# Kernel optimization log

Measured on AMD Instinct MI355X. Metric: run time of the kernel, lower is better.

Reference implementation:

```python
"""Two-layer interleaved hybrid trunk for a chunk-causal streaming encoder.

Layer i uses token mixer (i mod 2): 0 -> differential attention (Diff-Transformer),
1 -> DSA sparse attention (lightning indexer + top-k gathered keys). Every layer is
pre-RMSNorm token mixer + residual, then pre-RMSNorm squared-ReLU MLP + residual.
All softmax mixers use QK-norm and partial rotary (first quarter of each head dim,
theta=500000). Mixing is chunk-causal with chunks of 64 frames.

Inputs:  x (BATCH, SEQ, D_MODEL) float32, positions (BATCH, SEQ) int32, parameters
         stacked per mixer type (leading dim = number of layers using that mixer).
Output:  (BATCH, SEQ, D_MODEL)
"""
import math
import jax, jax.numpy as jnp
from jax import lax

D_MODEL = 1024
BATCH = 2
SEQ = 8192
DEPTH = 2

CHUNK = 64
Q_BLOCK = 128
ROPE_THETA = 500000.0
ROPE_FRACTION = 4
NORM_EPS = 1e-6
N_MIXERS = 2
DIFF_HEAD_DIM = 64
DIFF_HEADS = D_MODEL // (2 * DIFF_HEAD_DIM)
DIFF_V_DIM = 2 * DIFF_HEAD_DIM
DSA_HEAD_DIM = 64
DSA_HEADS = D_MODEL // DSA_HEAD_DIM
DSA_Q_RANK = D_MODEL // 4
IDX_HEADS = 8
IDX_DIM = 64
TOPK_MAX = 256
D_FF = 4 * D_MODEL

N_DIFF_LAYERS = (DEPTH + 1) // 2
N_DSA_LAYERS = DEPTH // 2


def rms_norm(x, g=None):
    xf = x.astype(jnp.float32)
    y = xf * lax.rsqrt(jnp.mean(xf * xf, axis=-1, keepdims=True) + NORM_EPS)
    if g is not None:
        y = y * g.astype(jnp.float32)
    return y.astype(x.dtype)


def rope_tables(positions, head_dim):
    rot = head_dim // ROPE_FRACTION
    inv = ROPE_THETA ** (-jnp.arange(0, rot, 2, dtype=jnp.float32) / rot)
    ang = positions.astype(jnp.float32)[..., None] * inv
    return jnp.cos(ang)[:, :, None, :], jnp.sin(ang)[:, :, None, :]


def apply_partial_rope(x, cos, sin):
    half = cos.shape[-1]
    rot = 2 * half
    x1 = x[..., :half].astype(jnp.float32)
    x2 = x[..., half:rot].astype(jnp.float32)
    r = jnp.concatenate([x1 * cos - x2 * sin, x2 * cos + x1 * sin], axis=-1).astype(x.dtype)
    return jnp.concatenate([r, x[..., rot:]], axis=-1)


def diff_attention(h, w_in, q_g, k_g, lam_q1, lam_k1, lam_q2, lam_k2, subln_g, w_out,
                   cos, sin, lam_init):
    B, S, _ = h.shape
    H, d = DIFF_HEADS, DIFF_HEAD_DIM
    proj = h @ w_in
    q, k, v = jnp.split(proj, [2 * H * d, 4 * H * d], axis=-1)
    q = apply_partial_rope(rms_norm(q.reshape(B, S, 2 * H, d), q_g), cos, sin) * (d ** -0.5)
    k = apply_partial_rope(rms_norm(k.reshape(B, S, 2 * H, d), k_g), cos, sin)
    q = q.reshape(B, S, H, 2, d)
    k = k.reshape(B, S, H, 2, d)
    v = v.reshape(B, S, H, DIFF_V_DIM)
    lam = (jnp.exp(jnp.sum(lam_q1.astype(jnp.float32) * lam_k1.astype(jnp.float32)))
           - jnp.exp(jnp.sum(lam_q2.astype(jnp.float32) * lam_k2.astype(jnp.float32)))
           + lam_init)
    n_blocks = S // Q_BLOCK
    key_chunk = jnp.arange(S) // CHUNK
    q_blocks = q.reshape(B, n_blocks, Q_BLOCK, H, 2, d).swapaxes(0, 1)

    def block(args):
        qb, start = args
        q_chunk = (start + jnp.arange(Q_BLOCK)) // CHUNK
        mask = key_chunk[None, :] <= q_chunk[:, None]
        s = jnp.einsum('bqhcd,bkhcd->bhcqk', qb, k).astype(jnp.float32)
        p = jax.nn.softmax(jnp.where(mask, s, -jnp.inf), axis=-1)
        a = p[:, :, 0] - lam * p[:, :, 1]
        return jnp.einsum('bhqk,bkhe->bqhe', a.astype(v.dtype), v)

    o = lax.map(block, (q_blocks, jnp.arange(n_blocks) * Q_BLOCK))
    o = o.swapaxes(0, 1).reshape(B, S, H, DIFF_V_DIM)
    o = rms_norm(o, subln_g) * (1.0 - lam_init)
    return o.reshape(B, S, H * DIFF_V_DIM) @ w_out


def dsa_attention(h, w_in, cq_g, w_uq, w_uq_idx, q_g, k_g, w_out, cos, sin):
    B, S, _ = h.shape
    H, d, R, HI, DI = DSA_HEADS, DSA_HEAD_DIM, DSA_Q_RANK, IDX_HEADS, IDX_DIM
    proj = h @ w_in
    c_q, k, v, k_idx, w_idx = jnp.split(
        proj, [R, R + H * d, R + 2 * H * d, R + 2 * H * d + DI], axis=-1)
    c_q = rms_norm(c_q, cq_g)
    q = (c_q @ w_uq).reshape(B, S, H, d)
    q_idx = apply_partial_rope((c_q @ w_uq_idx).reshape(B, S, HI, DI), cos, sin)
    k_idx = apply_partial_rope(rms_norm(k_idx)[:, :, None, :], cos, sin)[:, :, 0]
    w_idx = w_idx * ((HI ** -0.5) * (DI ** -0.5))
    q = apply_partial_rope(rms_norm(q, q_g), cos, sin) * (d ** -0.5)
    k = apply_partial_rope(rms_norm(k.reshape(B, S, H, d), k_g), cos, sin)
    v = v.reshape(B, S, H, d)
    topk = min(TOPK_MAX, S // 4)
    n_blocks = S // Q_BLOCK
    key_chunk = jnp.arange(S) // CHUNK
    qb_all = q.reshape(B, n_blocks, Q_BLOCK, H, d).swapaxes(0, 1)
    qib_all = q_idx.reshape(B, n_blocks, Q_BLOCK, HI, DI).swapaxes(0, 1)
    wb_all = w_idx.reshape(B, n_blocks, Q_BLOCK, HI).swapaxes(0, 1)
    gather = jax.vmap(lambda arr, ids: arr[ids])

    def block(args):
        qb, qib, wb, start = args
        q_chunk = (start + jnp.arange(Q_BLOCK)) // CHUNK
        mask = key_chunk[None, :] <= q_chunk[:, None]
        dots = jnp.einsum('bqhe,bke->bqhk', qib, k_idx).astype(jnp.float32)
        score = jnp.einsum('bqh,bqhk->bqk', wb.astype(jnp.float32), jax.nn.relu(dots))
        score = jnp.where(mask, score, -jnp.inf)
        vals, idx = lax.top_k(score, topk)
        valid = jnp.isfinite(vals)
        kg = gather(k, idx)
        vg = gather(v, idx)
        s = jnp.einsum('bqhd,bqkhd->bhqk', qb, kg).astype(jnp.float32)
        p = jax.nn.softmax(jnp.where(valid[:, None], s, -jnp.inf), axis=-1)
        return jnp.einsum('bhqk,bqkhd->bqhd', p.astype(vg.dtype), vg)

    o = lax.map(block, (qb_all, qib_all, wb_all, jnp.arange(n_blocks) * Q_BLOCK))
    o = o.swapaxes(0, 1).reshape(B, S, H * d)
    return o @ w_out


def sq_relu_mlp(h, w1, w2):
    u = jax.nn.relu(h @ w1)
    return (u * u) @ w2


def setup_inputs(seed: int = 0) -> dict:
    key = jax.random.key(seed)
    ks = iter(jax.random.split(key, 32))
    D = D_MODEL

    def nrm(shape, scale):
        return jax.random.normal(next(ks), shape, jnp.float32) * scale

    def gain(shape):
        return 1.0 + nrm(shape, 0.02)

    nA, nB = N_DIFF_LAYERS, N_DSA_LAYERS
    dsa_in = DSA_Q_RANK + 2 * DSA_HEADS * DSA_HEAD_DIM + IDX_DIM + IDX_HEADS
    x = nrm((BATCH, SEQ, D), 1.0)
    offset = jax.random.randint(next(ks), (BATCH, 1), 0, 4096, dtype=jnp.int32)
    positions = (offset + jnp.arange(SEQ, dtype=jnp.int32)[None, :]).astype(jnp.int32)
    return {
        "x": x,
        "positions": positions,
        "norm_mix": gain((DEPTH, D)),
        "norm_mlp": gain((DEPTH, D)),
        "mlp_w1": nrm((DEPTH, D, D_FF), D ** -0.5),
        "mlp_w2": nrm((DEPTH, D_FF, D), D_FF ** -0.5),
        "diff_w_in": nrm((nA, D, 6 * DIFF_HEADS * DIFF_HEAD_DIM), D ** -0.5),
        "diff_q_norm": gain((nA, DIFF_HEAD_DIM)),
        "diff_k_norm": gain((nA, DIFF_HEAD_DIM)),
        "diff_lam_q1": nrm((nA, DIFF_HEAD_DIM), 0.1),
        "diff_lam_k1": nrm((nA, DIFF_HEAD_DIM), 0.1),
        "diff_lam_q2": nrm((nA, DIFF_HEAD_DIM), 0.1),
        "diff_lam_k2": nrm((nA, DIFF_HEAD_DIM), 0.1),
        "diff_subln": gain((nA, DIFF_V_DIM)),
        "diff_w_out": nrm((nA, DIFF_HEADS * DIFF_V_DIM, D), (DIFF_HEADS * DIFF_V_DIM) ** -0.5),
        "dsa_w_in": nrm((nB, D, dsa_in), D ** -0.5),
        "dsa_cq_norm": gain((nB, DSA_Q_RANK)),
        "dsa_w_uq": nrm((nB, DSA_Q_RANK, DSA_HEADS * DSA_HEAD_DIM), DSA_Q_RANK ** -0.5),
        "dsa_w_uq_idx": nrm((nB, DSA_Q_RANK, IDX_HEADS * IDX_DIM), DSA_Q_RANK ** -0.5),
        "dsa_q_norm": gain((nB, DSA_HEAD_DIM)),
        "dsa_k_norm": gain((nB, DSA_HEAD_DIM)),
        "dsa_w_out": nrm((nB, DSA_HEADS * DSA_HEAD_DIM, D), (DSA_HEADS * DSA_HEAD_DIM) ** -0.5),
    }


def reference(x, positions, norm_mix, norm_mlp, mlp_w1, mlp_w2,
              diff_w_in, diff_q_norm, diff_k_norm, diff_lam_q1, diff_lam_k1,
              diff_lam_q2, diff_lam_k2, diff_subln, diff_w_out,
              dsa_w_in, dsa_cq_norm, dsa_w_uq, dsa_w_uq_idx, dsa_q_norm, dsa_k_norm,
              dsa_w_out):
    cos, sin = rope_tables(positions, DIFF_HEAD_DIM)
    for i in range(DEPTH):
        h = rms_norm(x, norm_mix[i])
        j = i // N_MIXERS
        if i % N_MIXERS == 0:
            lam_init = 0.8 - 0.6 * math.exp(-0.3 * i)
            mix = diff_attention(h, diff_w_in[j], diff_q_norm[j], diff_k_norm[j],
                                 diff_lam_q1[j], diff_lam_k1[j], diff_lam_q2[j],
                                 diff_lam_k2[j], diff_subln[j], diff_w_out[j],
                                 cos, sin, lam_init)
        else:
            mix = dsa_attention(h, dsa_w_in[j], dsa_cq_norm[j], dsa_w_uq[j],
                                dsa_w_uq_idx[j], dsa_q_norm[j], dsa_k_norm[j],
                                dsa_w_out[j], cos, sin)
        x = x + mix
        x = x + sq_relu_mlp(rms_norm(x, norm_mlp[i]), mlp_w1[i], mlp_w2[i])
    return x
```

## Files before the change

kernel.hip:

```cpp
#include <hip/hip_runtime.h>
#include <stdint.h>
#include <math.h>
#include <stdio.h>
#ifndef PROBE_PHASE
#define PROBE_PHASE (-1)
#endif
#define LAS __attribute__((address_space(3)))
#define GAS __attribute__((address_space(1)))
typedef unsigned short bf16_t;
typedef short bf16x8 __attribute__((ext_vector_type(8)));
typedef float f32x4 __attribute__((ext_vector_type(4)));
typedef float f32x16 __attribute__((ext_vector_type(16)));
typedef unsigned u32x4 __attribute__((ext_vector_type(4)));
typedef unsigned u32x2 __attribute__((ext_vector_type(2)));

constexpr int BATCH = 2, SEQ = 8192, DM = 1024, DFF = 4096, TOK = BATCH * SEQ;
constexpr float EPS = 1e-6f;
constexpr float LOG2E = 1.4426950408889634f;
constexpr int NIN1 = 2376, NIN1P = 2560;
constexpr size_t MiB = 1u << 20;
constexpr size_t WS_XB = 0, WS_Q = 32 * MiB, WS_K = 64 * MiB, WS_V = 96 * MiB, WS_U = 32 * MiB;
constexpr size_t WS_CQ = 160 * MiB, WS_QI = 168 * MiB, WS_KI = 184 * MiB, WS_MASK = 186 * MiB;
constexpr size_t WS_CS = 204 * MiB, WS_MISC = 205 * MiB, WS_PART = 206 * MiB, WS_CQP = 207 * MiB, WS_WIDX = 207 * MiB + 256 * 1024;
constexpr size_t WS_QIN = WS_MISC + 512 * 1024;
// ... 83 lines not shown
    const char* cA = (const char*)g.A + (size_t)cur.pm * tstep; const char* cB = (const char*)g.Bt + (size_t)cur.pn * tstep;
    S.a_ready(cur);
    if constexpr (SP2) {
        PG8_STAGE(PG8_SB(0, 0), cB, voffB); PG8_STAGE(PG8_SB(0, 1), cB + hstep, voffB); PG8_STAGE(PG8_SA(0, 0), cA, voffA); PG8_STAGE(PG8_SA(0, 1), cA + hstep, voffA);
        if (wr == 1) PG8_BAR;
        PG8_WAIT_V(2); PG8_BAR;
        PG8_STAGE(PG8_SB(1, 0), cB + kstep, voffB); PG8_STAGE(PG8_SA(1, 0), cA + kstep, voffA); PG8_STAGE(PG8_SB(1, 1), cB + hstep + kstep, voffB);
        PG8_WAIT_V(6); PG8_BAR;
    } else {
        PG8_STAGE(PG8_SB(0, 0), cB, voffB); PG8_STAGE(PG8_SA(0, 0), cA, voffA); PG8_STAGE(PG8_SB(0, 1), cB + hstep, voffB); PG8_STAGE(PG8_SA(0, 1), cA + hstep, voffA);
        if (wr == 1) PG8_BAR;
        PG8_WAIT_V(4); PG8_BAR;
        PG8_STAGE(PG8_SB(1, 0), cB + kstep, voffB); PG8_STAGE(PG8_SA(1, 0), cA + kstep, voffA); PG8_STAGE(PG8_SB(1, 1), cB + hstep + kstep, voffB);
        PG8_WAIT_V(6); PG8_BAR;
    }
    for (;;) {
        const bool has_next = S.next(ui + 1, nxt);
        const char* nA = has_next ? (const char*)g.A + (size_t)nxt.pm * tstep : cA; const char* nB = has_next ? (const char*)g.Bt + (size_t)nxt.pn * tstep : cB;
        for (int t = 0; t < nt; t += 2) {
            const bool last = (t == nt - 2);
            const char* a1 = cA + (size_t)(t + 1) * kstep;
            const char* a2 = last ? nA : cA + (size_t)(t + 2) * kstep; const char* b2 = last ? nB : cB + (size_t)(t + 2) * kstep;
            const char* a3 = a2 + kstep; const char* b3 = b2 + kstep;
            if (last && has_next) S.a_ready(nxt);
            if constexpr (SP2) {
            PG8_LDB(B0, 0, 0); PG8_LDB(B1, 0, 1); PG8_SCHED; PG8_LDA(At, 0, 0); PG8_STAGE(PG8_SA(1, 1), a1 + hstep, voffA);
            PG8_WAIT_V(8); PG8_WAIT_L(0); PG8_BAR; PG8_MMA(0, 0, At, B0); PG8_MMA(0, 1, At, B1); PG8_BAR; PG8_SCHED;
            PG8_LDA(At, 0, 1); PG8_STAGE(PG8_SB(0, 0), b2, voffB); PG8_STAGE(PG8_SB(0, 1), b2 + hstep, voffB); PG8_STAGE(PG8_SA(0, 0), a2, voffA);
            PG8_WAIT_V(8); PG8_WAIT_L(0); PG8_BAR; PG8_MMA(1, 0, At, B0); PG8_MMA(1, 1, At, B1); PG8_BAR; PG8_SCHED;
            PG8_LDB(B0, 1, 0); PG8_LDB(B1, 1, 1); PG8_SCHED; PG8_LDA(At, 1, 0); PG8_STAGE(PG8_SA(0, 1), a2 + hstep, voffA);
            PG8_WAIT_V(8); PG8_WAIT_L(0); PG8_BAR; PG8_MMA(0, 0, At, B0); PG8_MMA(0, 1, At, B1); PG8_BAR; PG8_SCHED;
            PG8_LDA(At, 1, 1); PG8_STAGE(PG8_SB(1, 0), b3, voffB); PG8_STAGE(PG8_SB(1, 1), b3 + hstep, voffB); PG8_STAGE(PG8_SA(1, 0), a3, voffA);
            PG8_WAIT_V(8); PG8_WAIT_L(0); PG8_BAR; PG8_MMA(1, 0, At, B0); PG8_MMA(1, 1, At, B1); PG8_BAR; PG8_SCHED;
            } else {
            PG8_LDB(B0, 0, 0); PG8_SCHED; PG8_LDA(At, 0, 0); PG8_STAGE(PG8_SA(1, 1), a1 + hstep, voffA);
            PG8_WAIT_L(8); PG8_BAR; PG8_WAIT_L(0); PG8_MMA(0, 0, At, B0); PG8_BAR; PG8_SCHED;
            PG8_LDB(B1, 0, 1); PG8_STAGE(PG8_SB(0, 0), b2, voffB);
            PG8_BAR; PG8_WAIT_L(0); PG8_MMA(0, 1, At, B1); PG8_BAR;
            PG8_LDA(At, 0, 1); PG8_STAGE(PG8_SA(0, 0), a2, voffA);
            PG8_BAR; PG8_WAIT_L(0); PG8_MMA(1, 0, At, B0); PG8_BAR; PG8_SCHED;
            PG8_STAGE(PG8_SB(0, 1), b2 + hstep, voffB);
            PG8_WAIT_V(6); PG8_BAR; PG8_MMA(1, 1, At, B1); PG8_BAR;
            PG8_LDB(B0, 1, 0); PG8_SCHED; PG8_LDA(At, 1, 0); PG8_STAGE(PG8_SA(0, 1), a2 + hstep, voffA);
            PG8_WAIT_L(8); PG8_BAR; PG8_WAIT_L(0); PG8_MMA(0, 0, At, B0); PG8_BAR; PG8_SCHED;
            PG8_LDB(B1, 1, 1); PG8_STAGE(PG8_SB(1, 0), b3, voffB);
            PG8_BAR; PG8_WAIT_L(0); PG8_MMA(0, 1, At, B1); PG8_BAR;
            PG8_LDA(At, 1, 1); PG8_STAGE(PG8_SA(1, 0), a3, voffA);
            PG8_BAR; PG8_WAIT_L(0); PG8_MMA(1, 0, At, B0); PG8_BAR; PG8_SCHED;
            PG8_STAGE(PG8_SB(1, 1), b3 + hstep, voffB);
            PG8_WAIT_V(6); PG8_BAR; PG8_MMA(1, 1, At, B1); PG8_BAR;
            }
        }
        if constexpr (ALIGN_EPI) { if (wr == 0) PG8_BAR; }
        if constexpr (!Epi::AFTER_DRAIN) { E(acc, cur, wr, wc, fr, fq); S.done(cur); }
        if (!has_next) break;
#pragma unroll
        for (int a = 0; a < 2; ++a)
#pragma unroll
            for (int b = 0; b < 2; ++b)
#pragma unroll
                for (int m = 0; m < 4; ++m)
#pragma unroll
                    for (int n = 0; n < 2; ++n) acc[a][b][m][n] = (f32x4){0.f, 0.f, 0.f, 0.f};
        cur = nxt; cA = nA; cB = nB; ++ui;
        if constexpr (ALIGN_EPI) { if (wr == 1) PG8_BAR; }
    }
    PG8_WAIT_V(0);
    if constexpr (!ALIGN_EPI) { if (wr == 0) PG8_BAR; }
    PG8_BAR;
    if constexpr (Epi::AFTER_DRAIN) { E.fused(acc, cur, wr, wc, fr, fq, lds, wid, lane); S.done(cur); }
#undef PG8_SA
#undef PG8_SB
#undef PG8_STAGE
#undef PG8_LDA
#undef PG8_LDB
#undef PG8_MMA
#undef PG8_WAIT_V
#undef PG8_WAIT_L
#undef PG8_BAR
#undef PG8_SCHED
}
}
typedef f32x4 acc_t[2][2][4][2];

__device__ __forceinline__ float rstd_from_parts16(const float* __restrict__ part, int row) {
    const f32x4* p = (const f32x4*)(part + (size_t)row * 16);
    const f32x4 a = p[0], b = p[1], c = p[2], d = p[3];
    const float s = ((a[0] + a[1]) + (a[2] + a[3])) + ((b[0] + b[1]) + (b[2] + b[3])) + ((c[0] + c[1]) + (c[2] + c[3])) + ((d[0] + d[1]) + (d[2] + d[3]));
    return 1.0f / sqrtf(s * (1.0f / 1024.0f) + EPS);
}
constexpr int EPI_TBL_OFF = 131072;
__device__ __forceinline__ void fill_rstd16(LAS float* T, const float* __restrict__ part, int pm, int wr, int lane) {
    const float r0 = rstd_from_parts16(part, pm * 256 + wr * 64 + lane), r1 = rstd_from_parts16(part, pm * 256 + 128 + wr * 64 + lane);
    T[lane] = r0; T[64 + lane] = r1;
}
__device__ __forceinline__ float quad_sum(float s) { s += __shfl_xor(s, 16); s += __shfl_xor(s, 32); return s; }
__device__ __forceinline__ float sumsq16(const f32x4 (&v)[2][2]) {
    float s = 0.f;
#pragma unroll
    for (int bj = 0; bj < 2; ++bj)
#pragma unroll
        for (int n = 0; n < 2; ++n) s += (v[bj][n][0] * v[bj][n][0] + v[bj][n][1] * v[bj][n][1]) + (v[bj][n][2] * v[bj][n][2] + v[bj][n][3] * v[bj][n][3]);
    return s;
}
__device__ __forceinline__ void head_norm_rope(f32x4 (&v)[2][2], bool do_norm, bool use_gain, const f32x4 (&g)[2][2], const float* __restrict__ cs_row, int fq, float scale) {
    if (do_norm) {
        const float ss = quad_sum(sumsq16(v));
// ... 393 lines not shown
        __builtin_amdgcn_sched_barrier(0);
    }
#pragma unroll
    for (int ks = 0; ks < 4; ++ks) pa[ks] = pn[ks];
}

constexpr int A0_STAGE = 32768;
template <int VAR = 0> __device__ __forceinline__ void attn0_unit(LAS unsigned char* lds, const int wave, int b, int h, int qb, const bf16_t* Q, const bf16_t* __restrict__ K, const bf16_t* __restrict__ V, bf16_t* O,
                                           float lam, const float* __restrict__ subg, float outscale, bool dry) {
    const int lane = fresh_lane(), r32 = lane & 31, hi = lane >> 5;
    const int cc = wave >> 2, rb = wave & 3;
    const size_t rowbase = (size_t)b * SEQ;
    const int q0 = qb * 128 + rb * 32;
    const int NT = 2 * qb + 2;
    const int mylast = 2 * qb + (rb >> 1);
    const int krow = 8 * wave + (lane >> 3), kch = att_k_src_chunk(krow, lane & 7);
    const bf16_t* ksrc0 = K + (rowbase + krow) * DM + (2 * h + 0) * 64 + kch * 8;
    const bf16_t* ksrc1 = K + (rowbase + krow) * DM + (2 * h + 1) * 64 + kch * 8;
    const int vp0 = wave, vp1 = wave + 8;
    const int vrow0 = 4 * vp0 + (lane >> 4), vrow1 = 4 * vp1 + (lane >> 4), vs = lane & 15;
    const bf16_t* vsrc0 = V + (rowbase + vrow0) * DM + h * 128 + ((((vs >> 2) ^ (vrow0 & 3)) << 2) | (vs & 3)) * 8;
    const bf16_t* vsrc1 = V + (rowbase + vrow1) * DM + h * 128 + ((((vs >> 2) ^ (vrow1 & 3)) << 2) | (vs & 3)) * 8;
    const unsigned ldsb = (unsigned)(unsigned long long)lds;
#define A0_ISSUE(t, st) do { const unsigned sb_ = (unsigned)__builtin_amdgcn_readfirstlane(ldsb + (st) * A0_STAGE); const size_t go_ = (size_t)(t) * 64 * DM; \
        glds16(ksrc0 + go_, sb_ + wave * 1024); glds16(ksrc1 + go_, sb_ + 8192 + wave * 1024); \
        glds16(vsrc0 + go_, sb_ + 16384 + vp0 * 1024); glds16(vsrc1 + go_, sb_ + 16384 + vp1 * 1024); } while (0)
    bf16x8 qr[4];
    { const bf16_t* Qw = Q + (rowbase + q0) * DM + (2 * h + cc) * 64;
#pragma unroll
      for (int d0 = 0; d0 < 4; ++d0) qr[d0] = *(const bf16x8*)(Qw + (size_t)r32 * DM + d0 * 16 + hi * 8); }
    A0_ISSUE(0, 0); A0_ISSUE(1, 1);
    f32x16 o[4]; o[0] = (f32x16){}; o[1] = (f32x16){}; o[2] = (f32x16){}; o[3] = (f32x16){};
    float l = 0.f;
    int koff[4], vboff[4];
    { const int sw = (r32 >> 1) & 7, q4 = (lane & 15) >> 2, vbase = (4 * hi + q4) * 256 + ((lane >> 4) & 1) * 32 + (lane & 3) * 8;
#pragma unroll
      for (int d = 0; d < 4; ++d) { koff[d] = r32 * 128 + (((2 * d + hi) ^ sw) << 4); vboff[d] = vbase + ((d ^ q4) << 6); } }
    if (wave >= 4) __builtin_amdgcn_s_setprio(1);
    bf16x8 pa[4]; pa[0] = (bf16x8){}; pa[1] = (bf16x8){}; pa[2] = (bf16x8){}; pa[3] = (bf16x8){};
    int sk = 0, sv = 3;
    for (int t = 0; t <= NT; ++t) {
        if (t + 1 < NT) ATT_WAIT_BAR_N(4); else ATT_WAIT_BAR();
        if (t + 2 < NT) A0_ISSUE(t + 2, ((sk + 2) & 3));
        if (t <= mylast + 1) {
            const LAS unsigned char* Kslot = lds + sk * A0_STAGE + cc * 8192;
            const LAS unsigned char* Vslot = lds + (t == 0 ? 0 : sv) * A0_STAGE + 16384;
            att_step<4, false, VAR>(o, o[0], pa, l, Kslot, Vslot, koff, vboff, qr, 0u, 0u, t <= mylast);
        }
        sv = sk; sk = (sk + 1) & 3;
    }
#undef A0_ISSUE
    __builtin_amdgcn_s_setprio(0);
    ATT_WAIT_BAR();
    l += __shfl_xor(l, 32);
    LAS float* wsf = (LAS float*)(lds + ATT_SCR + wave * 256);
    if (hi == 0) wsf[r32] = l;
    asm volatile("s_waitcnt lgkmcnt(0)" ::: "memory");
    float rli[16];
#pragma unroll
    for (int r = 0; r < 16; ++r) rli[r] = 1.0f / wsf[crow(r, hi)];
    LAS float* X = (LAS float*)lds;
    if (cc == 1) {
#pragma unroll
        for (int r = 0; r < 16; ++r)
#pragma unroll
            for (int d = 0; d < 4; ++d) X[(rb * 32 + crow(r, hi)) * 128 + d * 32 + r32] = o[d][r] * rli[r];
    }
    ATT_WAIT_BAR();
    if (cc == 0 && !dry) {
        float gsub[4];
#pragma unroll
        for (int d = 0; d < 4; ++d) gsub[d] = subg[d * 32 + r32] * outscale;
#pragma unroll
        for (int r = 0; r < 16; ++r) {
            float v[4]; float ss = 0.f;
#pragma unroll
            for (int d = 0; d < 4; ++d) { v[d] = o[d][r] * rli[r] - lam * X[(rb * 32 + crow(r, hi)) * 128 + d * 32 + r32]; ss += v[d] * v[d]; }
            ss += __shfl_xor(ss, 1); ss += __shfl_xor(ss, 2); ss += __shfl_xor(ss, 4); ss += __shfl_xor(ss, 8); ss += __shfl_xor(ss, 16);
            const float rn = 1.0f / sqrtf(ss * (1.0f / 128.0f) + EPS);
            bf16_t* op = O + (rowbase + q0 + crow(r, hi)) * DM + h * 128 + r32;
#pragma unroll
            for (int d = 0; d < 4; ++d) op[d * 32] = (bf16_t)(cvt_pk_bf16(v[d] * rn * gsub[d], 0.f) & 0xffffu);
        }
    }
    ATT_WAIT_BAR();
}
__device__ __forceinline__ void attn0_phase(LAS unsigned char* lds, const int wave, unsigned char* ws, const float* subln, bool dry) {
    const int G = gridDim.x, bx = blockIdx.x;
    const bf16_t* Q = (const bf16_t*)(ws + WS_Q); const bf16_t* K = (const bf16_t*)(ws + WS_K); const bf16_t* V = (const bf16_t*)(ws + WS_V);
    const float lam = *(const float*)(ws + WS_MISC);
    for (int vb = bx; vb < 256; vb += G) {
        const int x = vb & 7, j = vb >> 3;
#pragma unroll 1
        for (int i = 0; i < 4; ++i) {
            const int r = i >> 1, jj = (j + 16 * r) & 31, qb = (i & 1) ? 63 - jj : jj, bh = 2 * x + r;
#if defined(PROBE_ATT0_VAR)
            if (dry) attn0_unit<PROBE_ATT0_VAR>(lds, wave, bh >> 3, bh & 7, qb, Q, K, V, (bf16_t*)(ws + WS_Q), lam, subln, 0.8f, dry); else
#endif
            attn0_unit<0>(lds, wave, bh >> 3, bh & 7, qb, Q, K, V, (bf16_t*)(ws + WS_Q), lam, subln, 0.8f, dry);
        }
    }
}

constexpr int A1_STAGE = 16384;
constexpr int A1_MASK = ATT_NST * A1_STAGE;
template <int VAR = 0> __device__ __forceinline__ void attn1_unit(LAS unsigned char* lds, const int wave, int b, int h, int qb, const bf16_t* Q, const bf16_t* __restrict__ K, const bf16_t* __restrict__ V, bf16_t* O,
                                           const unsigned long long* __restrict__ MASK, bool dry) {
    const int lane = fresh_lane(), r32 = lane & 31, hi = lane >> 5;
    const size_t rowbase = (size_t)b * SEQ;
    const int q0 = qb * 256 + wave * 32;
    const int NT = 4 * qb + 4;
    const int mylast = 4 * qb + (wave >> 1);
    const int krow = 8 * wave + (lane >> 3);
    const bf16_t* ksrc = K + (rowbase + krow) * DM + h * 64 + att_k_src_chunk(krow, lane & 7) * 8;
    const bf16_t* vsrc = V + (rowbase + krow) * DM + h * 64 + ((lane & 7) ^ (((krow >> 1) & 1) << 2)) * 8;
    const unsigned ldsb = (unsigned)(unsigned long long)lds;
    const unsigned long long* mrow = MASK + (size_t)b * 128 * SEQ + q0;
#define A1_ISSUE(t, st) do { const unsigned sb_ = (unsigned)__builtin_amdgcn_readfirstlane(ldsb + (st) * A1_STAGE); const size_t go_ = (size_t)(t) * 64 * DM; \
        glds16(ksrc + go_, sb_ + wave * 1024); glds16(vsrc + go_, sb_ + 8192 + wave * 1024); \
        glds4((const unsigned*)(mrow + (size_t)(t) * SEQ) + lane, (unsigned)__builtin_amdgcn_readfirstlane(ldsb + A1_MASK + ((st) * NWAVES + wave) * 256)); } while (0)
    bf16x8 qr[4];
    { const bf16_t* Qw = Q + (rowbase + q0) * DM + h * 64;
#pragma unroll
      for (int d0 = 0; d0 < 4; ++d0) qr[d0] = *(const bf16x8*)(Qw + (size_t)r32 * DM + d0 * 16 + hi * 8); }
    A1_ISSUE(0, 0); A1_ISSUE(1, 1);
    f32x16 o[2]; o[0] = (f32x16){}; o[1] = (f32x16){};
    f32x16 ol = (f32x16){};
    float l = 0.f;
    int koff[4], vboff[2];
    { const int sw = (r32 >> 1) & 7, q4 = (lane & 15) >> 2, vbase = (4 * hi + q4) * 128 + ((lane >> 4) & 1) * 32 + (lane & 3) * 8;
#pragma unroll
      for (int d = 0; d < 4; ++d) koff[d] = r32 * 128 + (((2 * d + hi) ^ sw) << 4);
#pragma unroll
      for (int d = 0; d < 2; ++d) vboff[d] = vbase + ((d ^ ((q4 >> 1) & 1)) << 6); }
    bf16x8 pa[4]; pa[0] = (bf16x8){}; pa[1] = (bf16x8){}; pa[2] = (bf16x8){}; pa[3] = (bf16x8){};
    int sk = 0, sv = 3;
    if (wave >= 4) __builtin_amdgcn_s_setprio(1);
    for (int t = 0; t <= NT; ++t) {
        if (VAR & 32) { asm volatile("s_waitcnt vmcnt(0) lgkmcnt(0)" ::: "memory"); } else
        if (t + 1 < NT) ATT_WAIT_BAR_N(3); else ATT_WAIT_BAR();
        if (!(VAR & 64)) if (t + 2 < NT) A1_ISSUE(t + 2, ((sk + 2) & 3));
        const unsigned long long mw = *(const LAS unsigned long long*)(lds + A1_MASK + (sk * NWAVES + wave) * 256 + r32 * 8);
        const unsigned mlo = (unsigned)mw >> (4 * hi), mhi = (unsigned)(mw >> 32) >> (4 * hi);
        if (t <= mylast + 1) {
            const LAS unsigned char* Kslot = lds + sk * A1_STAGE;
            const LAS unsigned char* Vslot = lds + (t == 0 ? 0 : sv) * A1_STAGE + 8192;
            att_step<2, true, VAR>(o, ol, pa, l, Kslot, Vslot, koff, vboff, qr, mlo, mhi, t <= mylast);
        }
        sv = sk; sk = (sk + 1) & 3;
    }
#undef A1_ISSUE
    __builtin_amdgcn_s_setprio(0);
    if (dry) asm volatile("" :: "v"(o[0]), "v"(o[1]), "v"(ol));
    if (!dry)
#pragma unroll
    for (int r = 0; r < 16; ++r) {
        const float rl = 1.0f / ol[r];
        bf16_t* op = O + (rowbase + q0 + crow(r, hi)) * DM + h * 64 + r32;
        op[0] = (bf16_t)(cvt_pk_bf16(o[0][r] * rl, 0.f) & 0xffffu); op[32] = (bf16_t)(cvt_pk_bf16(o[1][r] * rl, 0.f) & 0xffffu);
    }
    (void)l;
    ATT_WAIT_BAR();
}
__device__ __forceinline__ void attn1_phase(LAS unsigned char* lds, const int wave, unsigned char* ws, bool dry) {
    const int G = gridDim.x, bx = blockIdx.x;
    const bf16_t* Q = (const bf16_t*)(ws + WS_Q); const bf16_t* K = (const bf16_t*)(ws + WS_K); const bf16_t* V = (const bf16_t*)(ws + WS_V);
    for (int vb = bx; vb < 256; vb += G) {
        const int x = vb & 7, j = vb >> 3;
#pragma unroll 1
        for (int i = 0; i < 4; ++i) {
            const int jj = (j + 16 * (i >> 1)) & 31, qb = (i & 1) ? 31 - jj : jj, bh = 4 * x + i;
#if defined(PROBE_ATT1_VAR)
            if (dry) attn1_unit<PROBE_ATT1_VAR>(lds, wave, bh >> 4, bh & 15, qb, Q, K, V, (bf16_t*)(ws + WS_Q), (const unsigned long long*)(ws + WS_MASK), dry); else
#endif
            attn1_unit<0>(lds, wave, bh >> 4, bh & 15, qb, Q, K, V, (bf16_t*)(ws + WS_Q), (const unsigned long long*)(ws + WS_MASK), dry);
        }
    }
}
constexpr int IX_NB = 512, IX_HSTR = 513, IX_CAP = 320, IX_BSTR = 257;
constexpr int IX_HIST = 0, IX_CK = 0, IX_CI = 32 * IX_CAP * 4, IX_BM = 66560, IX_META = IX_BM + 32 * IX_BSTR * 4 + 128;
static_assert(IX_CI + 32 * IX_CAP * 2 <= IX_BM && 32 * IX_HSTR * 4 <= IX_BM && IX_META + 512 <= RING_BYTES, "indexer LDS map");

__device__ __forceinline__ void ix_abs_fma(f32x16& sc, const f32x16& d, float ah) {
#pragma unroll
    for (int r = 0; r < 16; ++r) { float t = sc[r]; asm("v_fma_f32 %0, %1, |%2|, %0" : "+v"(t) : "v"(ah), "v"(d[r])); sc[r] = t; }
}
__device__ __forceinline__ void ix_scores(f32x16& sc, const bf16x8 (&kf)[4], const bf16x8 (&qf)[8][4], const bf16x8 (&qc)[4], const float (&ah)[8]) {
    sc = (f32x16){};
#pragma unroll
    for (int s = 0; s < 4; ++s) sc = __builtin_amdgcn_mfma_f32_32x32x16_bf16(kf[s], qc[s], sc, 0, 0, 0);
    f32x16 d0 = (f32x16){}, d1;
#pragma unroll
    for (int s = 0; s < 4; ++s) d0 = __builtin_amdgcn_mfma_f32_32x32x16_bf16(kf[s], qf[0][s], d0, 0, 0, 0);
    asm volatile("" : "+v"(sc), "+v"(d0));
    __builtin_amdgcn_sched_barrier(0);
#pragma unroll
    for (int h = 0; h < 8; h += 2) {
        d1 = (f32x16){};
#pragma unroll
        for (int s = 0; s < 4; ++s) d1 = __builtin_amdgcn_mfma_f32_32x32x16_bf16(kf[s], qf[h + 1][s], d1, 0, 0, 0);
        asm volatile("" : "+v"(d1), "+v"(d0), "+v"(sc));
        __builtin_amdgcn_sched_barrier(0);
        ix_abs_fma(sc, d0, ah[h]);
        asm volatile("" : "+v"(sc));
        __builtin_amdgcn_sched_barrier(0);
        if (h + 2 < 8) {
            d0 = (f32x16){};
#pragma unroll
            for (int s = 0; s < 4; ++s) d0 = __builtin_amdgcn_mfma_f32_32x32x16_bf16(kf[s], qf[h + 2][s], d0, 0, 0, 0);
            asm volatile("" : "+v"(d0), "+v"(d1), "+v"(sc));
        } else {
            asm volatile("s_nop 15\n\ts_nop 3" : "+v"(d1), "+v"(sc));
        }
        __builtin_amdgcn_sched_barrier(0);
        ix_abs_fma(sc, d1, ah[h + 1]);
        asm volatile("" : "+v"(sc));
        __builtin_amdgcn_sched_barrier(0);
    }
}
__device__ __forceinline__ void ix_combine(bf16x8 (&qc)[4], const bf16x8 (&qf)[8][4], const float (&ah)[8]) {
#pragma unroll
    for (int s = 0; s < 4; ++s) {
        float acc[8];
#pragma unroll
        for (int j = 0; j < 8; ++j) acc[j] = 0.f;
#pragma unroll
        for (int h = 0; h < 8; ++h)
#pragma unroll
            for (int j = 0; j < 8; ++j) acc[j] = __builtin_fmaf(ah[h], __uint_as_float((unsigned)(unsigned short)qf[h][s][j] << 16), acc[j]);
        u32x4 w; w.x = cvt_pk_bf16(acc[0], acc[1]); w.y = cvt_pk_bf16(acc[2], acc[3]); w.z = cvt_pk_bf16(acc[4], acc[5]); w.w = cvt_pk_bf16(acc[6], acc[7]);
        qc[s] = __builtin_bit_cast(bf16x8, w);
    }
}
__device__ __forceinline__ int ix_bin(float sc, float Rs, float scale) {
    const int b = (int)__builtin_fmaf(sc, scale, Rs);
    return b < 0 ? 0 : (b > IX_NB - 1 ? IX_NB - 1 : b);
}
__device__ __forceinline__ void ix_loadk(bf16x8 (&kf)[4], const bf16_t* KIb, int kt, int r32, int hi) {
    const bf16_t* p = KIb + (size_t)(kt * 32 + r32) * 64 + hi * 8;
#pragma unroll
    for (int s = 0; s < 4; ++s) kf[s] = *(const bf16x8*)(p + s * 16);
}

__device__ __forceinline__ void idx_unit(LAS unsigned char* lds, const int wave, unsigned char* ws, int b, int qt, const int dry) {
    const int lane = fresh_lane(), r32 = lane & 31, hi = lane >> 5, tid = wave * 64 + lane;
    const int chunk = qt >> 1;
    const size_t tok0 = (size_t)b * SEQ + (size_t)qt * 32;
    unsigned* MASK32 = (unsigned*)(ws + WS_MASK);
    if (chunk < 4) {
        if (!dry) for (int t = wave; t <= chunk; t += 8) MASK32[((size_t)(b * 128 + t) * SEQ + qt * 32 + r32) * 2 + hi] = 0xFFFFFFFFu;
        return;
    }
    const bf16_t* KIb = (const bf16_t*)(ws + WS_KI) + (size_t)b * SEQ * 64;
    LAS unsigned* HIST = (LAS unsigned*)(lds + IX_HIST);
    LAS float* CK = (LAS float*)(lds + IX_CK);
    LAS unsigned short* CI = (LAS unsigned short*)(lds + IX_CI);
    LAS unsigned* BM = (LAS unsigned*)(lds + IX_BM);
    LAS int* META = (LAS int*)(lds + IX_META);
#define IX_LOADQ(qf) do { const bf16_t* qp_ = (const bf16_t*)(ws + WS_QI) + (tok0 + r32) * 512 + hi * 8; \
        _Pragma("unroll") for (int h = 0; h < 8; ++h) _Pragma("unroll") for (int s = 0; s < 4; ++s) qf[h][s] = *(const bf16x8*)(qp_ + h * 64 + s * 16); } while (0)
    float a[8]; float R;
    { const float* np = (const float*)(ws + WS_QIN) + (tok0 + r32) * 8;
      const f32x4 n0 = *(const f32x4*)np, n1 = *(const f32x4*)(np + 4);
#pragma unroll
      for (int h = 0; h < 4; ++h) { a[h] = 0.5f * n0[h]; a[4 + h] = 0.5f * n1[h]; }
      R = (((fabsf(n0[0]) + fabsf(n0[1])) + (fabsf(n0[2]) + fabsf(n0[3]))) + ((fabsf(n1[0]) + fabsf(n1[1])) + (fabsf(n1[2]) + fabsf(n1[3])))) * 1.03f;
      R = fmaxf(R, 1e-30f); }
    const float scale = (float)(IX_NB / 2) / R, Rs = (float)(IX_NB / 2);
    const int nkt = 2 * (chunk + 1);
    for (int i = tid; i < 32 * IX_HSTR; i += NWAVES * 64) HIST[i] = 0u;
    for (int i = tid; i < 32 * IX_BSTR; i += NWAVES * 64) BM[i] = 0u;
    if (tid < 128) META[tid] = 0;
    LDS_WAIT(); __builtin_amdgcn_s_barrier(); asm volatile("" ::: "memory");
    {
        bf16x8 qf[8][4]; IX_LOADQ(qf);
        bf16x8 qc[4]; ix_combine(qc, qf, a);
        bf16x8 kf[4], kn[4];
        if (wave < nkt) ix_loadk(kf, KIb, wave, r32, hi);
#pragma unroll 1
        for (int kt = wave; kt < nkt; kt += 8) {
            if (kt + 8 < nkt) ix_loadk(kn, KIb, kt + 8, r32, hi);
            f32x16 sc;
            ix_scores(sc, kf, qf, qc, a);
#pragma unroll
            for (int r = 0; r < 16; ++r) {
                const int bin = ix_bin(sc[r], Rs, scale);
                __hip_atomic_fetch_add(HIST + r32 * IX_HSTR + bin, 1u, __ATOMIC_RELAXED, __HIP_MEMORY_SCOPE_WORKGROUP);
            }
#pragma unroll
            for (int s = 0; s < 4; ++s) kf[s] = kn[s];
        }
    }
    LDS_WAIT(); __builtin_amdgcn_s_barrier(); asm volatile("" ::: "memory");
#pragma unroll 1
    for (int i = 0; i < 4; ++i) {
        const int q = wave * 4 + i;
        int lane8 = 8 * lane; asm volatile("" : "+v"(lane8));
        unsigned wv[8]; unsigned c = 0;
#pragma unroll
        for (int w = 0; w < 8; ++w) { wv[w] = HIST[q * IX_HSTR + lane8 + w]; c += wv[w]; }
        unsigned x = c;
#pragma unroll
        for (int off = 1; off < 64; off <<= 1) { const unsigned y = __shfl_down(x, off); if (lane + off < 64) x += y; }
        const unsigned sx = x - c;
        if (sx < 256u && x >= 256u) {
            unsigned cum = sx; int found = 0, tb = 0, kr = 0, tc = 0;
#pragma unroll
            for (int w = 7; w >= 0; --w) {
                if (!found) { if (cum + wv[w] >= 256u) { found = 1; tb = lane8 + w; kr = 256 - (int)cum; tc = (int)wv[w]; } else cum += wv[w]; }
            }
            META[q] = tb; META[32 + q] = kr; META[64 + q] = tc;
        }
    }
    LDS_WAIT(); __builtin_amdgcn_s_barrier(); asm volatile("" ::: "memory");
    if (dry == 1) return;
    {
        const int tb = META[r32];
        bf16x8 qf[8][4]; IX_LOADQ(qf);
        bf16x8 qc[4]; ix_combine(qc, qf, a);
        bf16x8 kf[4], kn[4];
        if (wave < nkt) ix_loadk(kf, KIb, wave, r32, hi);
#pragma unroll 1
        for (int kt = wave; kt < nkt; kt += 8) {
            if (kt + 8 < nkt) ix_loadk(kn, KIb, kt + 8, r32, hi);
            f32x16 sc;
            ix_scores(sc, kf, qf, qc, a);
            unsigned bits = 0u;
#pragma unroll
            for (int r = 0; r < 16; ++r) {
                const int bin = ix_bin(sc[r], Rs, scale);
                const int pos = (r & 3) + 8 * (r >> 2);
                if (bin > tb) bits |= 1u << pos;
                if (bin == tb) {
                    const int p = __hip_atomic_fetch_add(META + 96 + r32, 1, __ATOMIC_RELAXED, __HIP_MEMORY_SCOPE_WORKGROUP);
                    if (p < IX_CAP) { CK[r32 * IX_CAP + p] = sc[r]; CI[r32 * IX_CAP + p] = (unsigned short)(kt * 32 + pos + 4 * hi); }
                }
            }
            bits <<= 4 * hi;
            bits |= __shfl_xor(bits, 32);
            if (hi == 0) BM[r32 * IX_BSTR + kt] = bits;
#pragma unroll
            for (int s = 0; s < 4; ++s) kf[s] = kn[s];
        }
    }
    LDS_WAIT(); __builtin_amdgcn_s_barrier(); asm volatile("" ::: "memory");
    if (dry == 2) return;
#pragma unroll 1
    for (int i = 0; i < 4; ++i) {
        const int q = wave * 4 + i;
        int c = META[96 + q]; c = c > IX_CAP ? IX_CAP : c;
        const int kr = META[32 + q];
        unsigned key[5]; int idx[5]; bool val[5];
#pragma unroll
        for (int sl = 0; sl < 5; ++sl) {
            const int e = lane + 64 * sl; val[sl] = e < c;
            const unsigned u = val[sl] ? __float_as_uint(CK[q * IX_CAP + e]) : 0u;
            key[sl] = (u & 0x80000000u) ? ~u : (u | 0x80000000u);
            idx[sl] = val[sl] ? (int)CI[q * IX_CAP + e] : 0x7fffffff;
        }
        unsigned prefix = 0u;
#pragma unroll 1
        for (int bit = 31; bit >= 0; --bit) {
            const unsigned trial = prefix | (1u << bit); int cnt = 0;
#pragma unroll
            for (int sl = 0; sl < 5; ++sl) cnt += __popcll(__ballot(val[sl] && key[sl] >= trial));
            if (cnt >= kr) prefix = trial;
        }
        int cgt = 0, ceq = 0;
#pragma unroll
        for (int sl = 0; sl < 5; ++sl) { cgt += __popcll(__ballot(val[sl] && key[sl] > prefix)); ceq += __popcll(__ballot(val[sl] && key[sl] == prefix)); }
        const int need = kr - cgt;
        int ithr = 0x7fffffff;
        if (need < ceq) {
            int pre = 0;
#pragma unroll 1
            for (int bit = 12; bit >= 0; --bit) {
                const int trial = pre | (1 << bit); int cnt = 0;
#pragma unroll
                for (int sl = 0; sl < 5; ++sl) cnt += __popcll(__ballot(val[sl] && key[sl] == prefix && idx[sl] < trial));
                if (cnt < need) pre = trial;
            }
            ithr = pre;
        }
#pragma unroll
        for (int sl = 0; sl < 5; ++sl)
            if (val[sl] && (key[sl] > prefix || (key[sl] == prefix && idx[sl] <= ithr)))
                __hip_atomic_fetch_or(BM + q * IX_BSTR + (idx[sl] >> 5), 1u << (idx[sl] & 31), __ATOMIC_RELAXED, __HIP_MEMORY_SCOPE_WORKGROUP);
    }
    LDS_WAIT(); __builtin_amdgcn_s_barrier(); asm volatile("" ::: "memory");
#undef IX_LOADQ
    if (dry) return;
    for (int t = wave; t <= chunk; t += 8) MASK32[((size_t)(b * 128 + t) * SEQ + qt * 32 + r32) * 2 + hi] = BM[r32 * IX_BSTR + 2 * t + hi];
    LDS_WAIT(); __builtin_amdgcn_s_barrier(); asm volatile("" ::: "memory");
}
__device__ __forceinline__ void idx_phase(LAS unsigned char* lds, const int wave, unsigned char* ws) {
    for (int v = blockIdx.x; v < 256; v += gridDim.x) {
        const int b = v >> 7, j = v & 127;
#pragma unroll 1
        for (int u = 0; u < 2; ++u) idx_unit(lds, wave, ws, b, u ? 255 - j : j, 0);
#if defined(PROBE_IDX_DRY)
#pragma unroll 1
        for (int u = 0; u < 4; ++u) idx_unit(lds, wave, ws, b, (u & 1) ? 255 - j : j, PROBE_IDX_DRY);
#endif
    }
}
struct Args { const float* in[22]; float* out; unsigned char* ws; int ph_lo, ph_hi, coop, pad; };
enum Phase { P_PRO = 0, P_IN0, P_ATT0, P_OUT0, P_UP0, P_DN0, P_IN1, P_QUP, P_IDX, P_ATT1, P_OUT1, P_UP1, P_DN1, P_N, P_BRIDGE = 20 };

constexpr int CTL_ROWCNT = 4096;
struct In1Order : pg8::StaticOrder {
    unsigned* cnt;
    __device__ __forceinline__ bool next(int i, pg8::Unit& u) const { if (!pg8::StaticOrder::next(i, u)) return false; u.pn = (u.pn == 1) ? 9 : (u.pn == 9) ? 1 : u.pn; return true; }
    __device__ __forceinline__ void a_ready(const pg8::Unit&) const {}
    __device__ __forceinline__ void done(const pg8::Unit& u) const {
        if (u.pn == 0 || u.pn == 9) {
            asm volatile("s_waitcnt vmcnt(0)" ::: "memory");
            __builtin_amdgcn_fence(__ATOMIC_RELEASE, "agent");
            asm volatile("s_waitcnt vmcnt(0)" ::: "memory");
            if (fresh_lane() == 0) (void)xb_add(&cnt[u.pm * 16], 1u);
        }
    }
};
__device__ __forceinline__ void qup_wait_rows(const pg8::StaticOrder& S, unsigned* cnt, unsigned* tmo) {
#pragma unroll 1
    for (int i = 0; i < 4; ++i) {
        pg8::Unit u; if (!S.next(i, u)) break;
        unsigned sp = 0;
        while (xb_ld(&cnt[u.pm * 16]) < 16u) { __builtin_amdgcn_s_sleep(1); if ((++sp & 255u) == 0u) { if (xb_ld(tmo)) break; if (sp > XB_SPIN_CAP) { atomicAdd(tmo, 1u); break; } } }
    }
    __builtin_amdgcn_fence(__ATOMIC_ACQUIRE, "agent");
}
template <class Epi> __device__ __forceinline__ void run_gemm(LAS unsigned char* lds, const int wave, const bf16_t* A, const bf16_t* Bt, int N, int K, const Epi& E) {
    pg8::Gemm g{A, Bt, TOK, N, K}; pg8::StaticOrder S; S.init(TOK, N, (int)gridDim.x, (int)blockIdx.x);
    pg8::gemm_phase<Epi, pg8::StaticOrder, true, true>(lds, g, S, E, wave, fresh_lane());
}

__global__ void __launch_bounds__(NWAVES * 64, 2) mk_fwd(Args args) {
    extern __shared__ __attribute__((aligned(16))) unsigned char lds_raw[];
    LAS unsigned char* lds = (LAS unsigned char*)lds_raw;
    const int wave = __builtin_amdgcn_readfirstlane(threadIdx.x >> 6);
    const int G = gridDim.x;
    unsigned char* ws = args.ws;
    const int lo = args.ph_lo, hi = args.ph_hi;
    volatile LAS unsigned* MISC = (volatile LAS unsigned*)(lds + MISC_OFF);
    { const int tid = wave * 64 + fresh_lane(); for (int u = tid; u < (LDS_BYTES - RING_BYTES) / 4; u += NWAVES * 64) ((LAS unsigned*)(lds + RING_BYTES))[u] = 0u; }
    __syncthreads();
    XcdBarrier bar; bar.bar = (unsigned*)(ws + WS_CTL); bar.x = 0; bar.st = nullptr;
    if (args.coop) bar = xcd_barrier_post((unsigned*)(ws + WS_CTL), MISC + 8);
#define IN(k) (lo <= (k) && (k) < hi)
#define NREP(k) ((PROBE_PHASE == (k)) ? 3 : 1)
#define SEAM(k) do { if (args.coop && IN(k) && IN((k) + 1)) xcd_barrier(bar, wave); } while (0)
    LAS float* ETBL = (LAS float*)(lds + EPI_TBL_OFF + wave * 512);
    bf16_t* XB = (bf16_t*)(ws + WS_XB); bf16_t* QB = (bf16_t*)(ws + WS_Q); bf16_t* KB = (bf16_t*)(ws + WS_K); bf16_t* VB = (bf16_t*)(ws + WS_V); bf16_t* UB = (bf16_t*)(ws + WS_U);
    float* PART = (float*)(ws + WS_PART); float* CS = (float*)(ws + WS_CS); float* LAM = (float*)(ws + WS_MISC);

// ... 104 lines not shown
```

Baseline: 1.910 ms.

## Batch top-k radix select across four queries and skip common key prefix bits

The indexer's per-query 32-bit radix select becomes one loop that handles four queries together. The loop starts at the highest bit that differs across keys, found by OR/AND shuffle reductions, and only visits slices that hold valid candidates. This is meant to cut the ballot/popcount iterations in the top-k selection. Several epilogues also recompute lane indices with fresh_lane() to lower register pressure across the main loops, and the probe loop is reorganised. Register use grows because keys for four queries stay live at once.

```diff
diff --git a/kernel.hip b/kernel.hip
--- a/kernel.hip
+++ b/kernel.hip
@@ -159,7 +159,7 @@
             }
         }
         if constexpr (ALIGN_EPI) { if (wr == 0) PG8_BAR; }
-        if constexpr (!Epi::AFTER_DRAIN) { E(acc, cur, wr, wc, fr, fq); S.done(cur); }
+        if constexpr (!Epi::AFTER_DRAIN) { const int le = fresh_lane(); E(acc, cur, wr, wc, le & 15, le >> 4); S.done(cur); }
         if (!has_next) break;
 #pragma unroll
         for (int a = 0; a < 2; ++a)
@@ -659,33 +659,34 @@
 #undef A0_ISSUE
     __builtin_amdgcn_s_setprio(0);
     ATT_WAIT_BAR();
+    const int lane_e = fresh_lane(), r32e = lane_e & 31, hie = lane_e >> 5;
     l += __shfl_xor(l, 32);
     LAS float* wsf = (LAS float*)(lds + ATT_SCR + wave * 256);
-    if (hi == 0) wsf[r32] = l;
+    if (hie == 0) wsf[r32e] = l;
     asm volatile("s_waitcnt lgkmcnt(0)" ::: "memory");
     float rli[16];
 #pragma unroll
-    for (int r = 0; r < 16; ++r) rli[r] = 1.0f / wsf[crow(r, hi)];
+    for (int r = 0; r < 16; ++r) rli[r] = 1.0f / wsf[crow(r, hie)];
     LAS float* X = (LAS float*)lds;
     if (cc == 1) {
 #pragma unroll
         for (int r = 0; r < 16; ++r)
 #pragma unroll
-            for (int d = 0; d < 4; ++d) X[(rb * 32 + crow(r, hi)) * 128 + d * 32 + r32] = o[d][r] * rli[r];
+            for (int d = 0; d < 4; ++d) X[(rb * 32 + crow(r, hie)) * 128 + d * 32 + r32e] = o[d][r] * rli[r];
     }
     ATT_WAIT_BAR();
     if (cc == 0 && !dry) {
         float gsub[4];
 #pragma unroll
-        for (int d = 0; d < 4; ++d) gsub[d] = subg[d * 32 + r32] * outscale;
+        for (int d = 0; d < 4; ++d) gsub[d] = subg[d * 32 + r32e] * outscale;
 #pragma unroll
         for (int r = 0; r < 16; ++r) {
             float v[4]; float ss = 0.f;
 #pragma unroll
-            for (int d = 0; d < 4; ++d) { v[d] = o[d][r] * rli[r] - lam * X[(rb * 32 + crow(r, hi)) * 128 + d * 32 + r32]; ss += v[d] * v[d]; }
+            for (int d = 0; d < 4; ++d) { v[d] = o[d][r] * rli[r] - lam * X[(rb * 32 + crow(r, hie)) * 128 + d * 32 + r32e]; ss += v[d] * v[d]; }
             ss += __shfl_xor(ss, 1); ss += __shfl_xor(ss, 2); ss += __shfl_xor(ss, 4); ss += __shfl_xor(ss, 8); ss += __shfl_xor(ss, 16);
             const float rn = 1.0f / sqrtf(ss * (1.0f / 128.0f) + EPS);
-            bf16_t* op = O + (rowbase + q0 + crow(r, hi)) * DM + h * 128 + r32;
+            bf16_t* op = O + (rowbase + q0 + crow(r, hie)) * DM + h * 128 + r32e;
 #pragma unroll
             for (int d = 0; d < 4; ++d) op[d * 32] = (bf16_t)(cvt_pk_bf16(v[d] * rn * gsub[d], 0.f) & 0xffffu);
         }
@@ -759,11 +760,12 @@
 #undef A1_ISSUE
     __builtin_amdgcn_s_setprio(0);
     if (dry) asm volatile("" :: "v"(o[0]), "v"(o[1]), "v"(ol));
+    const int lane_e = fresh_lane(), r32e = lane_e & 31, hie = lane_e >> 5;
     if (!dry)
 #pragma unroll
     for (int r = 0; r < 16; ++r) {
         const float rl = 1.0f / ol[r];
-        bf16_t* op = O + (rowbase + q0 + crow(r, hi)) * DM + h * 64 + r32;
+        bf16_t* op = O + (rowbase + q0 + crow(r, hie)) * DM + h * 64 + r32e;
         op[0] = (bf16_t)(cvt_pk_bf16(o[0][r] * rl, 0.f) & 0xffffu); op[32] = (bf16_t)(cvt_pk_bf16(o[1][r] * rl, 0.f) & 0xffffu);
     }
     (void)l;
@@ -844,7 +846,8 @@
     return b < 0 ? 0 : (b > IX_NB - 1 ? IX_NB - 1 : b);
 }
 __device__ __forceinline__ void ix_loadk(bf16x8 (&kf)[4], const bf16_t* KIb, int kt, int r32, int hi) {
-    const bf16_t* p = KIb + (size_t)(kt * 32 + r32) * 64 + hi * 8;
+    const int l_ = fresh_lane();
+    const bf16_t* p = KIb + (size_t)(unsigned)((kt * 32 + (l_ & 31)) * 64 + (l_ >> 5) * 8);
 #pragma unroll
     for (int s = 0; s < 4; ++s) kf[s] = *(const bf16x8*)(p + s * 16);
 }
@@ -864,7 +867,7 @@
     LAS unsigned short* CI = (LAS unsigned short*)(lds + IX_CI);
     LAS unsigned* BM = (LAS unsigned*)(lds + IX_BM);
     LAS int* META = (LAS int*)(lds + IX_META);
-#define IX_LOADQ(qf) do { const bf16_t* qp_ = (const bf16_t*)(ws + WS_QI) + (tok0 + r32) * 512 + hi * 8; \
+#define IX_LOADQ(qf) do { const int l_ = fresh_lane(); const bf16_t* qp_ = (const bf16_t*)(ws + WS_QI) + tok0 * 512 + (unsigned)((l_ & 31) * 512 + (l_ >> 5) * 8); \
         _Pragma("unroll") for (int h = 0; h < 8; ++h) _Pragma("unroll") for (int s = 0; s < 4; ++s) qf[h][s] = *(const bf16x8*)(qp_ + h * 64 + s * 16); } while (0)
     float a[8]; float R;
     { const float* np = (const float*)(ws + WS_QIN) + (tok0 + r32) * 8;
@@ -952,47 +955,69 @@
     }
     LDS_WAIT(); __builtin_amdgcn_s_barrier(); asm volatile("" ::: "memory");
     if (dry == 2) return;
+    {
+        const int q0 = wave * 4;
+        unsigned key[4][5]; int kr[4], cq[4]; unsigned prefix[4];
+        int maxc = 0; unsigned dmax = 0u;
+#pragma unroll
+        for (int i = 0; i < 4; ++i) {
+            int c = META[96 + q0 + i]; c = c > IX_CAP ? IX_CAP : c; cq[i] = c; maxc = c > maxc ? c : maxc;
+            kr[i] = META[32 + q0 + i];
+            unsigned orv = 0u, andv = 0xFFFFFFFFu;
+#pragma unroll
+            for (int sl = 0; sl < 5; ++sl) {
+                const int e = lane + 64 * sl; const bool v = e < c;
+                const unsigned u = v ? __float_as_uint(CK[(q0 + i) * IX_CAP + e]) : 0u;
+                const unsigned k = (u & 0x80000000u) ? ~u : (u | 0x80000000u);
+                key[i][sl] = v ? k : 0u; orv |= key[i][sl]; andv &= v ? k : 0xFFFFFFFFu;
+            }
+#pragma unroll
+            for (int o = 1; o < 64; o <<= 1) { orv |= (unsigned)__shfl_xor((int)orv, o); andv &= (unsigned)__shfl_xor((int)andv, o); }
+            const unsigned diff = orv ^ andv;
+            const unsigned low = diff ? (0xFFFFFFFFu >> __builtin_clz(diff)) : 0u;
+            prefix[i] = (c > 0) ? (andv & ~low) : 0u; dmax |= diff;
+        }
+        maxc = __builtin_amdgcn_readfirstlane(maxc); dmax = __builtin_amdgcn_readfirstlane(dmax);
+        const int nsl = (maxc + 63) >> 6;
 #pragma unroll 1
-    for (int i = 0; i < 4; ++i) {
-        const int q = wave * 4 + i;
-        int c = META[96 + q]; c = c > IX_CAP ? IX_CAP : c;
-        const int kr = META[32 + q];
-        unsigned key[5]; int idx[5]; bool val[5];
-#pragma unroll
-        for (int sl = 0; sl < 5; ++sl) {
-            const int e = lane + 64 * sl; val[sl] = e < c;
-            const unsigned u = val[sl] ? __float_as_uint(CK[q * IX_CAP + e]) : 0u;
-            key[sl] = (u & 0x80000000u) ? ~u : (u | 0x80000000u);
-            idx[sl] = val[sl] ? (int)CI[q * IX_CAP + e] : 0x7fffffff;
-        }
-        unsigned prefix = 0u;
+        for (int bit = dmax ? 31 - __builtin_clz(dmax) : -1; bit >= 0; --bit) {
+            int cnt[4] = {0, 0, 0, 0};
+#pragma unroll
+            for (int sl = 0; sl < 5; ++sl) if (sl < nsl) {
+#pragma unroll
+                for (int i = 0; i < 4; ++i) cnt[i] += __popcll(__ballot(key[i][sl] >= (prefix[i] | (1u << bit))));
+            }
+#pragma unroll
+            for (int i = 0; i < 4; ++i) prefix[i] = (cnt[i] >= kr[i]) ? (prefix[i] | (1u << bit)) : prefix[i];
+        }
+#pragma unroll
+        for (int i = 0; i < 4; ++i) {
+            const int q = q0 + i;
+            int cgt = 0, ceq = 0;
+#pragma unroll
+            for (int sl = 0; sl < 5; ++sl) if (sl < nsl) { const bool v = lane + 64 * sl < cq[i];
+                cgt += __popcll(__ballot(v && key[i][sl] > prefix[i])); ceq += __popcll(__ballot(v && key[i][sl] == prefix[i])); }
+            const int need = kr[i] - cgt;
+            int idx[5];
+#pragma unroll
+            for (int sl = 0; sl < 5; ++sl) { const int e = lane + 64 * sl; idx[sl] = (e < cq[i]) ? (int)CI[q * IX_CAP + e] : 0x7fffffff; }
+            int ithr = 0x7fffffff;
+            if (need < ceq) {
+                int pre = 0;
 #pragma unroll 1
-        for (int bit = 31; bit >= 0; --bit) {
-            const unsigned trial = prefix | (1u << bit); int cnt = 0;
-#pragma unroll
-            for (int sl = 0; sl < 5; ++sl) cnt += __popcll(__ballot(val[sl] && key[sl] >= trial));
-            if (cnt >= kr) prefix = trial;
-        }
-        int cgt = 0, ceq = 0;
-#pragma unroll
-        for (int sl = 0; sl < 5; ++sl) { cgt += __popcll(__ballot(val[sl] && key[sl] > prefix)); ceq += __popcll(__ballot(val[sl] && key[sl] == prefix)); }
-        const int need = kr - cgt;
-        int ithr = 0x7fffffff;
-        if (need < ceq) {
-            int pre = 0;
-#pragma unroll 1
-            for (int bit = 12; bit >= 0; --bit) {
-                const int trial = pre | (1 << bit); int cnt = 0;
-#pragma unroll
-                for (int sl = 0; sl < 5; ++sl) cnt += __popcll(__ballot(val[sl] && key[sl] == prefix && idx[sl] < trial));
-                if (cnt < need) pre = trial;
-            }
-            ithr = pre;
-        }
-#pragma unroll
-        for (int sl = 0; sl < 5; ++sl)
-            if (val[sl] && (key[sl] > prefix || (key[sl] == prefix && idx[sl] <= ithr)))
-                __hip_atomic_fetch_or(BM + q * IX_BSTR + (idx[sl] >> 5), 1u << (idx[sl] & 31), __ATOMIC_RELAXED, __HIP_MEMORY_SCOPE_WORKGROUP);
+                for (int bit = 12; bit >= 0; --bit) {
+                    const int trial = pre | (1 << bit); int cnt = 0;
+#pragma unroll
+                    for (int sl = 0; sl < 5; ++sl) cnt += __popcll(__ballot(lane + 64 * sl < cq[i] && key[i][sl] == prefix[i] && idx[sl] < trial));
+                    if (cnt < need) pre = trial;
+                }
+                ithr = pre;
+            }
+#pragma unroll
+            for (int sl = 0; sl < 5; ++sl)
+                if (lane + 64 * sl < cq[i] && (key[i][sl] > prefix[i] || (key[i][sl] == prefix[i] && idx[sl] <= ithr)))
+                    __hip_atomic_fetch_or(BM + q * IX_BSTR + (idx[sl] >> 5), 1u << (idx[sl] & 31), __ATOMIC_RELAXED, __HIP_MEMORY_SCOPE_WORKGROUP);
+        }
     }
     LDS_WAIT(); __builtin_amdgcn_s_barrier(); asm volatile("" ::: "memory");
 #undef IX_LOADQ
@@ -1003,11 +1028,12 @@
 __device__ __forceinline__ void idx_phase(LAS unsigned char* lds, const int wave, unsigned char* ws) {
     for (int v = blockIdx.x; v < 256; v += gridDim.x) {
         const int b = v >> 7, j = v & 127;
+#if defined(PROBE_IDX_DRY)
+#pragma unroll 1
+        for (int u = 0; u < 6; ++u) idx_unit(lds, wave, ws, b, (u & 1) ? 255 - j : j, u < 2 ? 0 : PROBE_IDX_DRY);
+#else
 #pragma unroll 1
         for (int u = 0; u < 2; ++u) idx_unit(lds, wave, ws, b, u ? 255 - j : j, 0);
-#if defined(PROBE_IDX_DRY)
-#pragma unroll 1
-        for (int u = 0; u < 4; ++u) idx_unit(lds, wave, ws, b, (u & 1) ? 255 - j : j, PROBE_IDX_DRY);
 #endif
     }
 }
```

After: 1.907 ms (median of 2 runs). About the same (-0.2%).
